# Kernel tuning notes

Measured on AMD Instinct MI355X. Metric: run time of the kernel, lower is better.

Reference implementation:

```python
import math
import jax, jax.numpy as jnp
from jax import lax
import numpy as np

D_MODEL = 1024
BATCH = 8
SEQ = 2048
DEPTH = 2
DEC_BATCH = 128
DEC_SEQ = 4

N_HEADS = 4
HEAD_DIM = 128
MIX_W = N_HEADS * HEAD_DIM
N_BRANCH = 3
CONV_W = 4
FFN_CONV_W = 3
D_FF = 2816
CHUNK = 64
EPS = 1e-6
IN_SPLITS = (3 * MIX_W, MIX_W, N_HEADS, N_HEADS,
             MIX_W, MIX_W, MIX_W, MIX_W, N_HEADS, N_HEADS,
             MIX_W, MIX_W, MIX_W, MIX_W,
             N_BRANCH * D_MODEL)
N_IN = sum(IN_SPLITS)


def _rmsnorm(x, g):
    xf = x.astype(jnp.float32)
    return (xf * lax.rsqrt(jnp.mean(xf * xf, -1, keepdims=True) + EPS) * g).astype(x.dtype)


def _group_rmsnorm(t, g):
    B, L, _ = t.shape
    th = t.reshape(B, L, N_HEADS, HEAD_DIM)
    th = th * lax.rsqrt(jnp.mean(th * th, -1, keepdims=True) + EPS)
    return th.reshape(B, L, MIX_W) * g.astype(jnp.float32)


def _l2norm(t):
    return t * lax.rsqrt(jnp.sum(t * t, -1, keepdims=True) + EPS)


def _heads(t):
    B, L, _ = t.shape
    return t.astype(jnp.float32).reshape(B, L, N_HEADS, HEAD_DIM).transpose(0, 2, 1, 3)


def _merge(t):
    B, H, L, D = t.shape
    return t.transpose(0, 2, 1, 3).reshape(B, L, H * D)


def _chunk_len(L):
    return CHUNK if L % CHUNK == 0 else L


def _to_chunks(t, c):
    B, H, L = t.shape[:3]
    return jnp.moveaxis(t.reshape(B, H, L // c, c, *t.shape[3:]), 2, 0)


def _from_chunks(t):
    Nc, B, H, c = t.shape[:4]
    return jnp.moveaxis(t, 0, 2).reshape(B, H, Nc * c, *t.shape[4:])


def _causal_conv(x, buf, w):
    W = w.shape[0]
    L = x.shape[1]
    xp = jnp.concatenate([buf.astype(x.dtype), x], axis=1)
    y = sum(w[j] * xp[:, j:j + L] for j in range(W))
    return y, xp[:, L:]


def _gated_delta(q, k, v, beta, g, S0):
    c = _chunk_len(q.shape[2])
    causal = jnp.tril(jnp.ones((c, c), bool))
    strict = jnp.tril(jnp.ones((c, c), bool), -1)
    eye = jnp.eye(c, dtype=jnp.float32)

    def step(S, inp):
        qc, kc, vc, bc, gc = inp
        G = jnp.cumsum(gc, -1)
        decay = jnp.exp(jnp.where(causal, G[..., :, None] - G[..., None, :], -jnp.inf))
        A = jnp.where(strict, bc[..., None] * decay * jnp.einsum('bhtd,bhsd->bhts', kc, kc), 0.0)
        eG = jnp.exp(G)[..., None]
        rhs = bc[..., None] * (vc - eG * jnp.einsum('bhtd,bhde->bhte', kc, S))
        u = lax.linalg.triangular_solve(eye + A, rhs, left_side=True, lower=True)
        qk = jnp.einsum('bhtd,bhsd->bhts', qc, kc) * decay
        o = eG * jnp.einsum('bhtd,bhde->bhte', qc, S) + jnp.einsum('bhts,bhse->bhte', qk, u)
        wl = jnp.exp(G[..., -1:] - G)[..., None]
        S_new = jnp.exp(G[..., -1])[..., None, None] * S + jnp.einsum('bhsd,bhse->bhde', kc * wl, u)
        return S_new, o

    S, o = lax.scan(step, S0, tuple(_to_chunks(t, c) for t in (q, k, v, beta, g)))
    return _from_chunks(o), S


def _mlstm(q, k, v, ig, lf, C0, n0, m0):
    c = _chunk_len(q.shape[2])
    causal = jnp.tril(jnp.ones((c, c), bool))

    def step(carry, inp):
        C, n, m = carry
        qc, kc, vc, ic, fc = inp
        F = jnp.cumsum(fc, -1)
        logD = jnp.where(causal, F[..., :, None] - F[..., None, :] + ic[..., None, :], -jnp.inf)
        b = F + m[..., None]
        mt = jnp.maximum(b, jnp.max(logD, -1))
        s = jnp.einsum('bhtd,bhsd->bhts', qc, kc) * jnp.exp(logD - mt[..., None])
        inter = jnp.exp(b - mt)
        num = jnp.einsum('bhts,bhse->bhte', s, vc) + inter[..., None] * jnp.einsum('bhtd,bhde->bhte', qc, C)
        den = jnp.sum(s, -1) + inter * jnp.einsum('bhtd,bhd->bht', qc, n)
        h = num / jnp.maximum(jnp.abs(den), jnp.exp(-mt))[..., None]
        m_new = mt[..., -1]
        wl = jnp.exp(F[..., -1:] - F + ic - m_new[..., None])
        d0 = jnp.exp(F[..., -1] + m - m_new)
        C_new = d0[..., None, None] * C + jnp.einsum('bhsd,bhse->bhde', kc * wl[..., None], vc)
        n_new = d0[..., None] * n + jnp.einsum('bhs,bhsd->bhd', wl, kc)
        return (C_new, n_new, m_new), h

    state, h = lax.scan(step, (C0, n0, m0), tuple(_to_chunks(t, c) for t in (q, k, v, ig, lf)))
    return _from_chunks(h), state


def _hgrn2(q, k, lg, i, S0):
    c = _chunk_len(q.shape[2])
    causal = jnp.tril(jnp.ones((c, c), bool))[..., None]

    def step(S, inp):
        qc, kc, lgc, ic = inp
        G = jnp.cumsum(lgc, axis=2)
        decay = jnp.exp(jnp.where(causal, G[:, :, :, None, :] - G[:, :, None, :, :], -jnp.inf))
        A = jnp.einsum('bhtsd,bhsd->bhts', qc[:, :, :, None, :] * decay, kc)
        o = jnp.einsum('bhtd,bhde->bhte', qc * jnp.exp(G), S) + jnp.einsum('bhts,bhse->bhte', A, ic)
        S_new = jnp.exp(G[:, :, -1])[..., None] * S + jnp.einsum('bhsd,bhse->bhde', kc * jnp.exp(G[:, :, -1:] - G), ic)
        return S_new, o

    S, o = lax.scan(step, S0, tuple(_to_chunks(t, c) for t in (q, k, lg, i)))
    return _from_chunks(o), S


def _layer(x, gdn_S, gdn_conv, m_C, m_n, m_m, h_S, ffn_conv,
           ln_mix, w_in, gdn_conv_w, gdn_A_log, gdn_dt_bias, gdn_norm,
           m_ibias, m_fbias, m_norm, lb, hgrn_norm, w_br, w_out,
           ln_ffn, w_up, ffn_conv_w, ffn_conv_b, w_down):
    f32 = jnp.float32
    B, L, _ = x.shape
    h = _rmsnorm(x, ln_mix)
    proj = h @ w_in
    (g_qkv, g_z, g_b, g_a, m_q, m_k, m_v, m_o, m_i, m_f,
     h_q, h_f, h_i, h_g, br_gate) = jnp.split(proj, np.cumsum(IN_SPLITS)[:-1].tolist(), axis=-1)

    g_qkv, gdn_conv_new = _causal_conv(g_qkv, gdn_conv, gdn_conv_w)
    gq, gk, gv = jnp.split(jax.nn.silu(g_qkv.astype(f32)), 3, axis=-1)
    gq = _l2norm(_heads(gq)) * HEAD_DIM ** -0.5
    gk = _l2norm(_heads(gk))
    beta = jax.nn.sigmoid(g_b.astype(f32)).transpose(0, 2, 1)
    g_log = (-jnp.exp(gdn_A_log.astype(f32)) * jax.nn.softplus(g_a.astype(f32) + gdn_dt_bias)).transpose(0, 2, 1)
    o, gdn_S_new = _gated_delta(gq, gk, _heads(gv), beta, g_log, gdn_S.astype(f32))
    o_gdn = _group_rmsnorm(_merge(o), gdn_norm) * jax.nn.silu(g_z.astype(f32))

    ig = (m_i.astype(f32) + m_ibias).transpose(0, 2, 1)
    lf = jax.nn.log_sigmoid(m_f.astype(f32) + m_fbias).transpose(0, 2, 1)
    hm, (m_C_new, m_n_new, m_m_new) = _mlstm(_heads(m_q), _heads(m_k) * HEAD_DIM ** -0.5, _heads(m_v),
                                             ig, lf, m_C.astype(f32), m_n.astype(f32), m_m.astype(f32))
    o_m = _group_rmsnorm(_merge(hm), m_norm) * jax.nn.sigmoid(m_o.astype(f32))

    fg = lb + (1.0 - lb) * jax.nn.sigmoid(h_f.astype(f32))
    ho, h_S_new = _hgrn2(_heads(jax.nn.silu(h_q.astype(f32))), _heads(1.0 - fg), _heads(jnp.log(fg)),
                         _heads(h_i), h_S.astype(f32))
    o_h = _group_rmsnorm(_merge(ho), hgrn_norm) * jax.nn.silu(h_g.astype(f32))

    outs = jnp.stack([o_gdn, o_m, o_h], axis=0).astype(x.dtype)
    br = jnp.einsum('nblc,ncd->blnd', outs, w_br)
    gate = jax.nn.sigmoid(br_gate.reshape(B, L, N_BRANCH, D_MODEL))
    x = x + (jnp.sum(gate * br, axis=2) @ w_out).astype(x.dtype)

    u = _rmsnorm(x, ln_ffn) @ w_up
    u, ffn_conv_new = _causal_conv(u, ffn_conv, ffn_conv_w)
    ua, ub = jnp.split(u + ffn_conv_b, 2, axis=-1)
    x = x + ((jax.nn.silu(ua) * ub) @ w_down).astype(x.dtype)

    dt = x.dtype
    new = (gdn_S_new.astype(dt), gdn_conv_new.astype(dt), m_C_new.astype(dt), m_n_new.astype(dt),
           m_m_new.astype(dt), h_S_new.astype(dt), ffn_conv_new.astype(dt))
    return x, new


def _trunk(x, gdn_S, gdn_conv, m_C, m_n, m_m, h_S, ffn_conv,
           ln_mix, w_in, gdn_conv_w, gdn_A_log, gdn_dt_bias, gdn_norm,
           m_ibias, m_fbias, m_norm, hgrn_lb, hgrn_norm, w_br, w_out,
           ln_ffn, w_up, ffn_conv_w, ffn_conv_b, w_down, ln_final):
    lb_all = jnp.cumsum(jax.nn.softmax(hgrn_lb.astype(jnp.float32), axis=0), axis=0)
    lb_all = lb_all - lb_all[0]
    per_layer = []
    for l in range(DEPTH):
        x, st = _layer(x, gdn_S[l], gdn_conv[l], m_C[l], m_n[l], m_m[l], h_S[l], ffn_conv[l],
                       ln_mix[l], w_in[l], gdn_conv_w[l], gdn_A_log[l], gdn_dt_bias[l], gdn_norm[l],
                       m_ibias[l], m_fbias[l], m_norm[l], lb_all[l], hgrn_norm[l], w_br[l], w_out[l],
                       ln_ffn[l], w_up[l], ffn_conv_w[l], ffn_conv_b[l], w_down[l])
        per_layer.append(st)
    stacked = tuple(jnp.stack(s, axis=0) for s in zip(*per_layer))
    return _rmsnorm(x, ln_final), stacked


def setup_inputs(seed: int = 0) -> dict:
    key = jax.random.key(seed)
    ks = jax.random.split(key, 32)
    f32 = jnp.float32
    H, Dh = N_HEADS, HEAD_DIM

    def nrm(k, shape, s):
        return jax.random.normal(k, shape, f32) * s

    dt = jnp.exp(jax.random.uniform(ks[12], (DEPTH, H), f32) * (math.log(0.1) - math.log(0.001)) + math.log(0.001))
    return {
        'x_prompt': nrm(ks[0], (BATCH, SEQ, D_MODEL), 1.0),
        'x_sample': nrm(ks[1], (DEC_BATCH, DEC_SEQ, D_MODEL), 1.0),
        'state_gdn_S': nrm(ks[2], (DEPTH, DEC_BATCH, H, Dh, Dh), 0.05),
        'state_gdn_conv': nrm(ks[3], (DEPTH, DEC_BATCH, CONV_W - 1, 3 * MIX_W), 1.0),
        'state_mlstm_C': nrm(ks[4], (DEPTH, DEC_BATCH, H, Dh, Dh), 0.05),
        'state_mlstm_n': nrm(ks[5], (DEPTH, DEC_BATCH, H, Dh), 0.1),
        'state_mlstm_m': nrm(ks[6], (DEPTH, DEC_BATCH, H), 1.0),
        'state_hgrn_S': nrm(ks[7], (DEPTH, DEC_BATCH, H, Dh, Dh), 0.5),
        'state_ffn_conv': nrm(ks[8], (DEPTH, DEC_BATCH, FFN_CONV_W - 1, 2 * D_FF), 1.0),
        'ln_mix': 1.0 + nrm(ks[9], (DEPTH, D_MODEL), 0.02),
        'w_in': nrm(ks[10], (DEPTH, D_MODEL, N_IN), D_MODEL ** -0.5),
        'gdn_conv_w': nrm(ks[11], (DEPTH, CONV_W, 3 * MIX_W), CONV_W ** -0.5),
        'gdn_A_log': jnp.log(jax.random.uniform(ks[13], (DEPTH, H), f32, 1.0, 16.0)),
        'gdn_dt_bias': dt + jnp.log(-jnp.expm1(-dt)),
        'gdn_norm': 1.0 + nrm(ks[14], (DEPTH, MIX_W), 0.02),
        'm_ibias': nrm(ks[15], (DEPTH, H), 0.1),
        'm_fbias': 3.0 + 3.0 * jax.random.uniform(ks[16], (DEPTH, H), f32),
# ... rest of the reference not shown
```

## Files before the change

kernel.hip:

```cpp
#include <hip/hip_runtime.h>
#include <hip/hip_cooperative_groups.h>
#include <cstdio>
namespace cg = cooperative_groups;
namespace pg8 {
#define PG8_LAS __attribute__((address_space(3)))
typedef unsigned short bf16_t;
typedef short bf16x8 __attribute__((ext_vector_type(8)));
typedef float f32x4 __attribute__((ext_vector_type(4)));
typedef unsigned u32x4 __attribute__((ext_vector_type(4)));
constexpr int BM = 256, BK = 64, HALF = 128, HTB = HALF * BK * 2  , STAGE_BYTES = 8 * HTB, NXCD = 8, WGM = 8;

__host__ __device__ __forceinline__ int lds_byte(int r, int c) { const int st = (r >> 4) * 2 + (c >> 5), rr = r & 15, cc = c & 31, ob = rr * 64 + cc * 2; return st * 1024 + (ob ^ (((ob >> 9) & 1) << 5)); }
__host__ __device__ __forceinline__ void stage_rc(int b, int& R, int& C) { const int st = b / 1024, sb = b % 1024, swz = sb ^ (((sb >> 9) & 1) << 5); R = (st >> 1) * 16 + swz / 64; C = (st & 1) * 32 + (swz % 64) / 2; }
__host__ __device__ __forceinline__ int perm32(int rho) { const int n = rho >> 4, i = rho & 15; return 8 * (i >> 2) + 4 * n + (i & 3); }

struct Unit { int pm, pn; };
struct Gemm { const bf16_t* A; const bf16_t* Bt; int M, N, K; };

struct StaticOrder {
    int nM, nN, nwg, G, c;
    __host__ __device__ void init(int M, int N, int G_, int c_) { nM = M / BM; nN = N / BM; nwg = nM * nN; G = G_; c = c_; }
    __host__ __device__ bool next(int i, Unit& u) const {
        const long L = (long)i * G + c; if (L >= nwg) return false;
        int wgid = (int)L; { const int q = nwg / NXCD, r = nwg % NXCD, xcd = wgid % NXCD, off = wgid / NXCD; wgid = (xcd < r ? xcd * (q + 1) : r * (q + 1) + (xcd - r) * q) + off; }
// ... 184 lines not shown
constexpr float QSCALE = 0.08838834764831845f;

constexpr size_t O_Y = 0;
constexpr size_t O_P_GS = (size_t)MT * DM;
constexpr size_t O_P_GC = O_P_GS + (size_t)2 * 8 * 4 * 128 * 128;
constexpr size_t O_P_MC = O_P_GC + (size_t)2 * 8 * 3 * 1536;
constexpr size_t O_P_MN = O_P_MC + (size_t)2 * 8 * 4 * 128 * 128;
constexpr size_t O_P_MM = O_P_MN + (size_t)2 * 8 * 4 * 128;
constexpr size_t O_P_HS = O_P_MM + (size_t)2 * 8 * 4;
constexpr size_t O_P_FC = O_P_HS + (size_t)2 * 8 * 4 * 128 * 128;
constexpr size_t O_S_GS = O_P_FC + (size_t)2 * 8 * 2 * 5632;
constexpr size_t O_S_GC = O_S_GS + (size_t)2 * 128 * 4 * 128 * 128;
constexpr size_t O_S_MC = O_S_GC + (size_t)2 * 128 * 3 * 1536;
constexpr size_t O_S_MN = O_S_MC + (size_t)2 * 128 * 4 * 128 * 128;
constexpr size_t O_S_MM = O_S_MN + (size_t)2 * 128 * 4 * 128;
constexpr size_t O_S_HS = O_S_MM + (size_t)2 * 128 * 4;
constexpr size_t O_S_FC = O_S_HS + (size_t)2 * 128 * 4 * 128 * 128;
constexpr size_t O_END  = O_S_FC + (size_t)2 * 128 * 2 * 5632;

constexpr size_t W_WIN = 0;
constexpr size_t W_WBR = W_WIN + (size_t)N1 * 1024 * 2;
constexpr size_t W_WOUT = W_WBR + (size_t)3 * 1024 * 512 * 2;
constexpr size_t W_WUP = W_WOUT + (size_t)1024 * 1024 * 2;
constexpr size_t W_WDN = W_WUP + (size_t)NUP * 1024 * 2;
constexpr size_t W_HBF = W_WDN + (size_t)1024 * DFF * 2;
constexpr size_t W_PROJ = W_HBF + (size_t)MT * 1024 * 2;
constexpr size_t W_ACT = W_PROJ + (size_t)MT * NUP * 2;
constexpr size_t W_OUTS = W_PROJ + (size_t)MT * N1 * 2;
constexpr size_t W_GATES = W_OUTS + (size_t)3 * MT * 512 * 2;
constexpr size_t W_DEN = W_GATES + (size_t)MT * 16 * 4;
constexpr size_t W_MT = W_DEN + (size_t)MT * 4 * 4;
constexpr size_t W_BAR = W_MT + (size_t)MT * 4 * 4;
constexpr size_t W_END = W_BAR + 16384;

constexpr int LDS_BYTES = 131072 + 16;

struct Params { const float* in[28]; float* out; unsigned char* ws; };
enum { I_XP = 0, I_XS, I_SGS, I_SGC, I_SMC, I_SMN, I_SMM, I_SHS, I_SFC, I_LNMIX, I_WIN, I_GCW, I_ALOG, I_DTB, I_GNORM, I_MIB, I_MFB, I_MNORM, I_HLB, I_HNORM,
       I_WBR, I_WOUT, I_LNFFN, I_WUP, I_FCW, I_FCB, I_WDN, I_LNF };

typedef const float* const __attribute__((address_space(4))) * kargp_t;
__device__ __forceinline__ const float* argp(int i) { kargp_t kp = (kargp_t)__builtin_amdgcn_kernarg_segment_ptr(); asm volatile("" : "+s"(i)); return kp[i]; }
__device__ __forceinline__ int bidx() { int b = (int)blockIdx.x; asm volatile("" : "+s"(b)); return b; }
__device__ __forceinline__ int gdim() { int g = (int)gridDim.x; asm volatile("" : "+s"(g)); return g; }
#define PIN(i) argp(i)
#define POUT ((float*)argp(28))
#define PWS ((unsigned char*)argp(29))
__device__ __forceinline__ float bf2f(bf16_t b) { return __uint_as_float(((unsigned)b) << 16); }
__device__ __forceinline__ float bflo(unsigned u) { return __uint_as_float(u << 16); }
__device__ __forceinline__ float bfhi(unsigned u) { return __uint_as_float(u & 0xffff0000u); }
__device__ __forceinline__ bf16_t f2bf(float f) { return (bf16_t)(pg8::cvt_pk_bf16(f, 0.f) & 0xffffu); }
__device__ __forceinline__ float sigm(float x) { return __builtin_amdgcn_rcpf(1.f + __expf(-x)); }
__device__ __forceinline__ float silu(float x) { return x * sigm(x); }
template <int CTRL> __device__ __forceinline__ float dppf(float x) { return __builtin_bit_cast(float, __builtin_amdgcn_update_dpp(0, __builtin_bit_cast(int, x), CTRL, 0xf, 0xf, true)); }
__device__ __forceinline__ float grp_sum8(float x) { x += dppf<0xB1>(x); x += dppf<0x4E>(x); x += dppf<0x141>(x); return x; }
__device__ __forceinline__ float grp_sum16(float x) { x = grp_sum8(x); x += dppf<0x140>(x); return x; }
__device__ __forceinline__ float wave_sum(float x) { x = grp_sum16(x); x += __shfl_xor(x, 16); x += __shfl_xor(x, 32); return x; }
template <int T> __device__ __forceinline__ float grp_sum(float x) { if constexpr (T == 16) return grp_sum16(x); else return grp_sum8(x); }

__device__ __forceinline__ int win_srccol(int n0) { const int blk = n0 >> 9, r = n0 & 511; int base;
    if (blk < 4) base = blk * 512; else if (blk < 8) base = 2056 + (blk - 4) * 512; else if (blk < 12) base = 4112 + (blk - 8) * 512; else base = 6160 + (blk - 12) * 512;
    return base + r; }
__device__ __forceinline__ void conv_T(const float* __restrict__ src, int ld, bf16_t* __restrict__ dst, int K, int N, bool winmap, float* tile, int& tcount) {
    int tid_ = threadIdx.x; asm volatile("" : "+v"(tid_)); const int tid = tid_, ntn = N / 64, ntiles = ntn * (K / 64);
    for (int t = bidx() - (tcount % gdim()); t < ntiles; t += gdim()) {
        if (t < 0) continue;
        const int tn = t % ntn, tk = t / ntn, n0 = tn * 64, k0 = tk * 64, sc0 = winmap ? win_srccol(n0) : n0;
        __syncthreads();
        { const int kk = tid >> 4, n4 = (tid & 15) * 4;
#pragma unroll
          for (int pp = 0; pp < 2; ++pp) { const float4 v = *(const float4*)(src + (size_t)(k0 + kk + 32 * pp) * ld + sc0 + n4); float* tp = tile + (kk + 32 * pp) * 65 + n4; tp[0] = v.x; tp[1] = v.y; tp[2] = v.z; tp[3] = v.w; } }
        __syncthreads();
        { const int n = tid >> 3, k8 = (tid & 7) * 8; float f[8];
#pragma unroll
          for (int i = 0; i < 8; ++i) f[i] = tile[(k8 + i) * 65 + n];
          u32x4_t o; o[0] = pg8::cvt_pk_bf16(f[0], f[1]); o[1] = pg8::cvt_pk_bf16(f[2], f[3]); o[2] = pg8::cvt_pk_bf16(f[4], f[5]); o[3] = pg8::cvt_pk_bf16(f[6], f[7]);
          *(u32x4_t*)(dst + (size_t)(n0 + n) * K + k0 + k8) = o; }
    }
    tcount += ntiles;
}

__device__ __forceinline__ void phase_rmsnorm(const Params& p, int l, const float* xa, const float* xb, const float* __restrict__ gw, bf16_t* __restrict__ hout, bool do_gates, float* sm) {
    int tid_ = threadIdx.x; asm volatile("" : "+v"(tid_)); const int tid = tid_, lane = tid & 63, w = tid >> 6;
    float* wgT = sm;
    if (do_gates) {
        const float* win = PIN(I_WIN) + (size_t)l * 1024 * NIN;
        __syncthreads();
        for (int i = tid; i < 16 * 1024; i += 512) { const int k = i >> 4, j = i & 15; const int gc = j < 8 ? 2048 + j : 4104 + (j - 8); wgT[j * 1024 + k] = win[(size_t)k * NIN + gc]; }
        __syncthreads();
    }
    float4 g4[4];
#pragma unroll
    for (int i = 0; i < 4; ++i) g4[i] = *(const float4*)(gw + lane * 4 + 256 * i);
    for (int row = bidx() * 8 + w; row < MT; row += gdim() * 8) {
        const float* xr = row < MP ? xa + (size_t)row * DM : xb + (size_t)(row - MP) * DM;
        float4 v[4]; float ss = 0.f;
#pragma unroll
        for (int i = 0; i < 4; ++i) { v[i] = *(const float4*)(xr + lane * 4 + 256 * i); ss += v[i].x * v[i].x + v[i].y * v[i].y + v[i].z * v[i].z + v[i].w * v[i].w; }
        ss = wave_sum(ss);
        const float rstd = rsqrtf(ss * (1.f / 1024.f) + EPS);
#pragma unroll
        for (int i = 0; i < 4; ++i) { v[i].x *= rstd * g4[i].x; v[i].y *= rstd * g4[i].y; v[i].z *= rstd * g4[i].z; v[i].w *= rstd * g4[i].w;
            u32x2_t o; o[0] = pg8::cvt_pk_bf16(v[i].x, v[i].y); o[1] = pg8::cvt_pk_bf16(v[i].z, v[i].w);
            *(u32x2_t*)(hout + (size_t)row * DM + lane * 4 + 256 * i) = o; }
        if (do_gates) {
            float mine = 0.f;
#pragma unroll
            for (int j = 0; j < 16; ++j) { float a = 0.f;
#pragma unroll
                for (int i = 0; i < 4; ++i) { const float4 wv = *(const float4*)(wgT + j * 1024 + lane * 4 + 256 * i); a += v[i].x * wv.x + v[i].y * wv.y + v[i].z * wv.z + v[i].w * wv.w; }
// ... 9 lines not shown
}

struct EpiProj {
    static constexpr bool PERM = true, AFTER_DRAIN = false;
    bf16_t* O; int ldc; int actmode;
    __device__ __forceinline__ void operator()(const f32x4 (&acc)[2][2][4][2], const pg8::Unit& u, int wr, int wc, int fr, int fq) const {
        const int row0 = u.pm * 256 + wr * 64 + fr, col0 = u.pn * 256 + wc * 32 + 8 * fq;
        int act = 0;
        if (actmode) { const int pn = u.pn; act = (pn >= 24 || pn == 14 || pn == 15) ? 2 : ((pn == 6 || pn == 7 || pn == 16 || pn == 17 || pn == 22 || pn == 23) ? 1 : 0); }
#pragma unroll
        for (int ai = 0; ai < 2; ++ai)
#pragma unroll
            for (int m = 0; m < 4; ++m) { bf16_t* rowp = O + (size_t)(row0 + ai * 128 + m * 16) * ldc + col0;
#pragma unroll
                for (int bj = 0; bj < 2; ++bj) { float v[8];
#pragma unroll
                    for (int i = 0; i < 4; ++i) { v[i] = acc[ai][bj][m][0][i]; v[4 + i] = acc[ai][bj][m][1][i]; }
                    if (act == 1) {
#pragma unroll
                        for (int i = 0; i < 8; ++i) v[i] = silu(v[i]); }
                    else if (act == 2) {
#pragma unroll
                        for (int i = 0; i < 8; ++i) v[i] = sigm(v[i]); }
                    u32x4_t o; o[0] = pg8::cvt_pk_bf16(v[0], v[1]); o[1] = pg8::cvt_pk_bf16(v[2], v[3]); o[2] = pg8::cvt_pk_bf16(v[4], v[5]); o[3] = pg8::cvt_pk_bf16(v[6], v[7]);
                    *(u32x4_t*)(rowp + bj * 128) = o; } }
    }
};
struct EpiMerge {
    static constexpr bool PERM = true, AFTER_DRAIN = false;
    const bf16_t* G; bf16_t* Mx; int first;
    __device__ __forceinline__ void operator()(const f32x4 (&acc)[2][2][4][2], const pg8::Unit& u, int wr, int wc, int fr, int fq) const {
        const int row0 = u.pm * 256 + wr * 64 + fr, col0 = u.pn * 256 + wc * 32 + 8 * fq;
#pragma unroll
        for (int ai = 0; ai < 2; ++ai)
#pragma unroll
            for (int m = 0; m < 4; ++m) { const size_t row = (size_t)(row0 + ai * 128 + m * 16);
#pragma unroll
                for (int bj = 0; bj < 2; ++bj) { const int col = col0 + bj * 128;
                    const u32x4_t g = *(const u32x4_t*)(G + row * N1 + col); float v[8];
#pragma unroll
                    for (int i = 0; i < 4; ++i) { v[i] = acc[ai][bj][m][0][i]; v[4 + i] = acc[ai][bj][m][1][i]; }
#pragma unroll
                    for (int i = 0; i < 4; ++i) { v[2 * i] *= bflo(g[i]); v[2 * i + 1] *= bfhi(g[i]); }
                    bf16_t* mp = Mx + row * DM + col;
                    if (!first) { const u32x4_t o = *(const u32x4_t*)mp;
#pragma unroll
                        for (int i = 0; i < 4; ++i) { v[2 * i] += bflo(o[i]); v[2 * i + 1] += bfhi(o[i]); } }
                    u32x4_t o; o[0] = pg8::cvt_pk_bf16(v[0], v[1]); o[1] = pg8::cvt_pk_bf16(v[2], v[3]); o[2] = pg8::cvt_pk_bf16(v[4], v[5]); o[3] = pg8::cvt_pk_bf16(v[6], v[7]);
                    *(u32x4_t*)mp = o; } }
    }
};
struct EpiResid {
    static constexpr bool PERM = false, AFTER_DRAIN = false;
    float* X;
    __device__ __forceinline__ void operator()(const f32x4 (&acc)[2][2][4][2], const pg8::Unit& u, int wr, int wc, int fr, int fq) const {
        const int row0 = u.pm * 256 + wr * 64 + fr, col0 = u.pn * 256 + wc * 32 + 4 * fq;
#pragma unroll
        for (int ai = 0; ai < 2; ++ai)
#pragma unroll
            for (int m = 0; m < 4; ++m) { float* rowp = X + (size_t)(row0 + ai * 128 + m * 16) * DM + col0;
#pragma unroll
                for (int bj = 0; bj < 2; ++bj)
#pragma unroll
                    for (int n = 0; n < 2; ++n) { f32x4* q = (f32x4*)(rowp + bj * 128 + n * 16); *q = *q + acc[ai][bj][m][n]; } }
    }
};
__device__ __forceinline__ void phase_gdnprep(const Params& p, int l) {
    int tid_ = threadIdx.x; asm volatile("" : "+v"(tid_)); const int tid = tid_, j = tid & 15;
    const bf16_t* proj = (const bf16_t*)(PWS + W_PROJ);
    bf16_t* qkd = (bf16_t*)(PWS + W_HBF); bf16_t* vd = (bf16_t*)(PWS + W_OUTS);
    const float* cw = PIN(I_GCW) + (size_t)l * 4 * 1536; const float* cst = PIN(I_SGC) + (size_t)l * NBS * 3 * 1536;
    const int ngroups = MT * 12;
    for (int gid = bidx() * 32 + (tid >> 4); gid < ngroups; gid += gdim() * 32) {
        const int r = gid / 12, part = gid - r * 12, col = part * 128 + 8 * j;
        const bool samp = r >= MP; const int t = samp ? ((r - MP) & 3) : (r & (SEQ - 1)), b2 = samp ? ((r - MP) >> 2) : 0;
        float y[8];
#pragma unroll
        for (int i = 0; i < 8; ++i) y[i] = 0.f;
#pragma unroll
        for (int jj = 0; jj < 4; ++jj) { const int tt = t - 3 + jj; float x[8];
            if (tt >= 0) { const u32x4_t raw = *(const u32x4_t*)(proj + (size_t)(r - 3 + jj) * N1 + col);
#pragma unroll
                for (int i = 0; i < 4; ++i) { x[2 * i] = bflo(raw[i]); x[2 * i + 1] = bfhi(raw[i]); } }
            else if (samp) { const float* cp = cst + (size_t)(b2 * 3 + 3 + tt) * 1536 + col; const float4 a0 = *(const float4*)cp, a1 = *(const float4*)(cp + 4);
                x[0] = a0.x; x[1] = a0.y; x[2] = a0.z; x[3] = a0.w; x[4] = a1.x; x[5] = a1.y; x[6] = a1.z; x[7] = a1.w; }
            else {
#pragma unroll
                for (int i = 0; i < 8; ++i) x[i] = 0.f; }
            const float4 w0 = *(const float4*)(cw + jj * 1536 + col), w1 = *(const float4*)(cw + jj * 1536 + col + 4);
            y[0] += w0.x * x[0]; y[1] += w0.y * x[1]; y[2] += w0.z * x[2]; y[3] += w0.w * x[3]; y[4] += w1.x * x[4]; y[5] += w1.y * x[5]; y[6] += w1.z * x[6]; y[7] += w1.w * x[7]; }
        float ss = 0.f;
#pragma unroll
        for (int i = 0; i < 8; ++i) { y[i] = silu(y[i]); ss += y[i] * y[i]; }
        ss = grp_sum16(ss);
        const float scl = part < 4 ? rsqrtf(ss + EPS) * QSCALE : (part < 8 ? rsqrtf(ss + EPS) : 1.f);
        u32x4_t o; o[0] = pg8::cvt_pk_bf16(y[0] * scl, y[1] * scl); o[1] = pg8::cvt_pk_bf16(y[2] * scl, y[3] * scl); o[2] = pg8::cvt_pk_bf16(y[4] * scl, y[5] * scl); o[3] = pg8::cvt_pk_bf16(y[6] * scl, y[7] * scl);
        if (part < 8) *(u32x4_t*)(qkd + (size_t)r * 1024 + col) = o; else *(u32x4_t*)(vd + (size_t)r * 512 + (col - 1024)) = o;
    }
}

typedef float f2 __attribute__((ext_vector_type(2)));
typedef float f4 __attribute__((ext_vector_type(4)));
template <int MIX>
__device__ __forceinline__ void scan_prompt_item(const Params& p, int l, int b, int h, int cgp, float* sm) {
    constexpr int T = (MIX == 0) ? 16 : 8, NG = 128 / (4 * T), NP = 2 * NG, CPW = 64 / T, CPG = 8 * CPW, TB = 32, BUFSZ = 10624, NBLK = SEQ / TB;
    int tid_ = threadIdx.x; asm volatile("" : "+v"(tid_)); const int tid = tid_, lane = tid & 63, w = tid >> 6, c = lane / T, j = lane % T;
    const int col = w * CPW + c, ecol = cgp * CPG + col;
    float* misc = sm + 2 * BUFSZ; float* gsc = misc; float* mcar = misc + 64;
    const float* gates = (const float*)(PWS + W_GATES);
    bf16_t* outp = (bf16_t*)(PWS + W_OUTS) + (size_t)MIX * MT * 512;
    const size_t rb = (size_t)b * SEQ;
    const int c8 = (tid & 31) * 8, srow = tid >> 5;
    const bf16_t* qsrc; size_t qld; const bf16_t* vsrc; size_t vld;
    if (MIX == 0) { qsrc = (const bf16_t*)(PWS + W_HBF) + rb * 1024 + (c8 < 128 ? h * 128 + c8 : 512 + h * 128 + (c8 - 128)); qld = 1024;
        vsrc = (const bf16_t*)(PWS + W_OUTS) + rb * 512 + h * 128 + cgp * 32; vld = 512; }
    else { const int base = MIX == 1 ? 2048 : 4096; qsrc = (const bf16_t*)(PWS + W_PROJ) + rb * N1 + base + (c8 < 128 ? h * 128 + c8 : 512 + h * 128 + (c8 - 128)); qld = N1;
        vsrc = (const bf16_t*)(PWS + W_PROJ) + rb * N1 + base + 1024 + h * 128 + cgp * 64; vld = N1; }
    constexpr int VPC = CPG / 8;
    const int vs = tid / VPC, vc8 = (tid % VPC) * 8; const bool vact = tid < TB * VPC;
    float lb8[8];
#pragma unroll
    for (int i = 0; i < 8; ++i) lb8[i] = 0.f;
    if (MIX == 2 && l > 0 && c8 >= 128) { const float* hl = PIN(I_HLB);
#pragma unroll
        for (int i = 0; i < 8; ++i) { const int cc = h * 128 + (c8 - 128) + i; lb8[i] = sigm(hl[512 + cc] - hl[cc]); } }
    f2 S2[NP];
#pragma unroll
    for (int i = 0; i < NP; ++i) S2[i] = (f2){0.f, 0.f};
    float nn = 0.f, okeep = 0.f;
    u32x4_t rq[2], rv; float rg0 = 0.f, rg1 = 0.f;
    rv = (u32x4_t){0u, 0u, 0u, 0u};
#define SCAN_ISSUE(t0_) do { \
        _Pragma("unroll") for (int i_ = 0; i_ < 2; ++i_) rq[i_] = *(const u32x4_t*)(qsrc + (size_t)((t0_) + srow + 16 * i_) * qld); \
        if (vact) rv = *(const u32x4_t*)(vsrc + (size_t)((t0_) + vs) * vld + vc8); \
        if (MIX != 2 && tid < TB) { const size_t r_ = rb + (t0_) + tid; rg0 = gates[r_ * 16 + (MIX == 0 ? 0 : 8) + h]; rg1 = gates[r_ * 16 + (MIX == 0 ? 4 : 12) + h]; } } while (0)
#define SCAN_FINISH(B_) do { float* qk_ = (B_); float* vv_ = (B_) + 8192; float* sc_ = (B_) + 10240; \
        _Pragma("unroll") for (int i_ = 0; i_ < 2; ++i_) { float x_[8]; \
            _Pragma("unroll") for (int e_ = 0; e_ < 4; ++e_) { x_[2 * e_] = bflo(rq[i_][e_]); x_[2 * e_ + 1] = bfhi(rq[i_][e_]); } \
            if (MIX == 2 && c8 >= 128) { _Pragma("unroll") for (int e_ = 0; e_ < 8; ++e_) x_[e_] = lb8[e_] + (1.f - lb8[e_]) * sigm(x_[e_]); } \
            float* d_ = qk_ + (srow + 16 * i_) * 256 + c8; *(f4*)d_ = (f4){x_[0], x_[1], x_[2], x_[3]}; *(f4*)(d_ + 4) = (f4){x_[4], x_[5], x_[6], x_[7]}; } \
        if (vact) { float* d_ = vv_ + vs * 64 + vc8; *(f4*)d_ = (f4){bflo(rv[0]), bfhi(rv[0]), bflo(rv[1]), bfhi(rv[1])}; *(f4*)(d_ + 4) = (f4){bflo(rv[2]), bfhi(rv[2]), bflo(rv[3]), bfhi(rv[3])}; } \
        if (MIX == 0 && tid < TB) { sc_[tid * 4] = rg0; sc_[tid * 4 + 1] = rg1; } \
        if (MIX == 1 && tid < TB) { gsc[tid * 2] = rg0; gsc[tid * 2 + 1] = rg1; } } while (0)
#define SCAN_CHAIN(B_) do { if (tid == 64) { float* sc_ = (B_) + 10240; float m_ = mcar[0]; \
            for (int s_ = 0; s_ < TB; ++s_) { const float ig_ = gsc[2 * s_], lf_ = gsc[2 * s_ + 1]; const float mn_ = fmaxf(lf_ + m_, ig_); \
                sc_[s_ * 4] = __expf(lf_ + m_ - mn_); sc_[s_ * 4 + 1] = __expf(ig_ - mn_) * QSCALE; sc_[s_ * 4 + 2] = mn_; m_ = mn_; } \
            mcar[0] = m_; } } while (0)
    if (MIX == 1 && tid == 64) mcar[0] = 0.f;
    __syncthreads();
    SCAN_ISSUE(0);
    SCAN_FINISH(sm);
    __syncthreads();
    if (MIX == 1) { SCAN_CHAIN(sm); __syncthreads(); }
#pragma unroll 1
    for (int blk = 0; blk < NBLK; ++blk) {
        const int t0 = blk * TB;
        float* B = sm + (blk & 1) * BUFSZ; float* Bn = sm + ((blk & 1) ^ 1) * BUFSZ;
        const float* qk = B; const float* vv = B + 8192; const float* sc = B + 10240; float* denp = B + 10368;
        if (blk + 1 < NBLK) SCAN_ISSUE(t0 + TB);
        f4 qa[2][NG], ka[2][NG]; float va[2], sa[2], sb[2], kda[2], qda[2];
#define SCAN_LOADOPS(slot_, s_) do { const float* qs_ = qk + (s_) * 256; \
            _Pragma("unroll") for (int g_ = 0; g_ < NG; ++g_) { qa[slot_][g_] = *(const f4*)(qs_ + g_ * 4 * T + 4 * j); ka[slot_][g_] = *(const f4*)(qs_ + 128 + g_ * 4 * T + 4 * j); } \
            va[slot_] = vv[(s_) * 64 + col]; \
            if (MIX != 2) { sa[slot_] = sc[(s_) * 4]; sb[slot_] = sc[(s_) * 4 + 1]; } \
            if (MIX == 1) { const int dn_ = 16 * w + (lane & 15); kda[slot_] = qs_[128 + dn_]; qda[slot_] = qs_[dn_]; } } while (0)
        SCAN_LOADOPS(0, 0);
#pragma unroll 1
        for (int sg = 0; sg < TB; sg += T) {
#pragma unroll
            for (int ss = 0; ss < T; ++ss) {
                const int s = sg + ss; constexpr int dummy = 0; (void)dummy;
                const int cur = ss & 1, nxt = cur ^ 1;
                SCAN_LOADOPS(nxt, (s + 1) & (TB - 1));
                __builtin_amdgcn_sched_barrier(0);
                f2 qq[NP], kk[NP];
#pragma unroll
                for (int g = 0; g < NG; ++g) { qq[2 * g] = qa[cur][g].xy; qq[2 * g + 1] = qa[cur][g].zw; kk[2 * g] = ka[cur][g].xy; kk[2 * g + 1] = ka[cur][g].zw; }
                const float v = va[cur];
                f2 oa = (f2){0.f, 0.f}, ob = (f2){0.f, 0.f};
                if (MIX == 0) {
                    const float beta = sa[cur], a = sb[cur];
                    f2 ka2 = kk[0] * S2[0], kb2 = kk[1] * S2[1];
#pragma unroll
                    for (int i = 2; i < NP; i += 2) { ka2 = kk[i] * S2[i] + ka2; kb2 = kk[i + 1] * S2[i + 1] + kb2; }
                    ka2 = ka2 + kb2;
                    const float ks = grp_sum<T>(ka2.x + ka2.y);
                    const float u = beta * (v - a * ks);
                    const f2 a2 = (f2){a, a}, u2 = (f2){u, u};
#pragma unroll
                    for (int i = 0; i < NP; i += 2) { S2[i] = S2[i] * a2 + kk[i] * u2; S2[i + 1] = S2[i + 1] * a2 + kk[i + 1] * u2; oa = qq[i] * S2[i] + oa; ob = qq[i + 1] * S2[i + 1] + ob; }
                } else if (MIX == 1) {
                    const float fp = sa[cur], ip = sb[cur], iv = ip * v;
                    const f2 f2v = (f2){fp, fp}, iv2 = (f2){iv, iv};
#pragma unroll
                    for (int i = 0; i < NP; i += 2) { S2[i] = S2[i] * f2v + kk[i] * iv2; S2[i + 1] = S2[i + 1] * f2v + kk[i + 1] * iv2; oa = qq[i] * S2[i] + oa; ob = qq[i + 1] * S2[i + 1] + ob; }
                    nn = fp * nn + ip * kda[cur]; const float dp = grp_sum16(qda[cur] * nn);
                    denp[s * 8 + w] = dp;
                } else {
                    const f2 v2 = (f2){v, v};
#pragma unroll
                    for (int i = 0; i < NP; i += 2) { S2[i] = kk[i] * (S2[i] - v2) + v2; S2[i + 1] = kk[i + 1] * (S2[i + 1] - v2) + v2; oa = qq[i] * S2[i] + oa; ob = qq[i + 1] * S2[i + 1] + ob; }
                }
                oa = oa + ob;
                const float o = grp_sum<T>(oa.x + oa.y);
                okeep = (ss == j) ? o : okeep;
            }
            outp[(rb + t0 + sg + j) * 512 + h * 128 + ecol] = f2bf(okeep);
        }
#undef SCAN_LOADOPS
        if (blk + 1 < NBLK) SCAN_FINISH(Bn);
        __syncthreads();
        if (MIX == 1) {
            if (cgp == 0 && tid < TB) { float d = 0.f;
#pragma unroll
                for (int i = 0; i < 8; ++i) d += denp[tid * 8 + i];
                const size_t r = rb + t0 + tid; ((float*)(PWS + W_DEN))[r * 4 + h] = d; ((float*)(PWS + W_MT))[r * 4 + h] = sc[tid * 4 + 2]; }
            if (blk + 1 < NBLK) SCAN_CHAIN(Bn);
            __syncthreads();
        }
    }
#undef SCAN_ISSUE
#undef SCAN_FINISH
#undef SCAN_CHAIN
    const size_t sidx = ((size_t)(l * NBP + b) * NH + h);
    float* So = POUT + (MIX == 0 ? O_P_GS : (MIX == 1 ? O_P_MC : O_P_HS)) + sidx * 16384;
#pragma unroll
    for (int g = 0; g < NG; ++g) { const int d0 = g * 4 * T + 4 * j;
        So[(size_t)(d0 + 0) * 128 + ecol] = S2[2 * g].x; So[(size_t)(d0 + 1) * 128 + ecol] = S2[2 * g].y; So[(size_t)(d0 + 2) * 128 + ecol] = S2[2 * g + 1].x; So[(size_t)(d0 + 3) * 128 + ecol] = S2[2 * g + 1].y; }
    if (MIX == 1 && cgp == 0) {
        if (lane < 16) POUT[O_P_MN + sidx * 128 + 16 * w + lane] = nn;
        if (tid == 64) POUT[O_P_MM + sidx] = mcar[0];
    }
    __syncthreads();
}

__device__ __forceinline__ void scan_sample_item(const Params& p, int l, int mix, int b, int h, float* sm) {
    int tid_ = threadIdx.x; asm volatile("" : "+v"(tid_)); const int tid = tid_, lane = tid & 63, w = tid >> 6, e = tid & 127, dg = tid >> 7;
    float* qk = sm; float* vv = sm + 1024; float* gs = sm + 1536; float* red = sm + 1600; float* dpart = sm + 1600 + 4096;
    const bf16_t* proj = (const bf16_t*)(PWS + W_PROJ);
    const float* gates = (const float*)(PWS + W_GATES);
    bf16_t* outp = (bf16_t*)(PWS + W_OUTS) + (size_t)mix * MT * 512;
    const size_t rs = (size_t)MP + (size_t)b * SSEQ;
    const size_t sidx = ((size_t)(l * NBS + b) * NH + h);
    const float* Sin = (mix == 0 ? PIN(I_SGS) : (mix == 1 ? PIN(I_SMC) : PIN(I_SHS))) + sidx * 16384;
    float S[32];
#pragma unroll
    for (int i = 0; i < 32; ++i) S[i] = Sin[(size_t)(32 * dg + i) * 128 + e];
    __syncthreads();
    for (int idx = tid; idx < 4 * 384; idx += 512) { const int s = idx / 384, ch = idx - s * 384; float val;
        if (mix == 0) { val = ch < 256 ? bf2f(((const bf16_t*)(PWS + W_HBF))[(rs + s) * 1024 + (ch >> 7) * 512 + h * 128 + (ch & 127)]) : bf2f(outp[(rs + s) * 512 + h * 128 + (ch - 256)]);
        } else if (mix == 1) { const int colx = 2048 + (ch >> 7) * 512 + h * 128 + (ch & 127); val = bf2f(proj[(rs + s) * N1 + colx]); }
        else { const int colx = 4096 + (ch >> 7) * 512 + h * 128 + (ch & 127); val = bf2f(proj[(rs + s) * N1 + colx]);
            if (ch >= 128 && ch < 256) { float lbv = 0.f; if (l > 0) { const float* hl = PIN(I_HLB); const int cc = h * 128 + (ch & 127); lbv = sigm(hl[512 + cc] - hl[cc]); } val = lbv + (1.f - lbv) * sigm(val); } }
        if (ch < 256) qk[s * 256 + ch] = val; else vv[s * 128 + ch - 256] = val; }
    if (tid < 4) { const size_t r = rs + tid;
        if (mix == 0) { gs[tid * 4] = gates[r * 16 + h]; gs[tid * 4 + 1] = gates[r * 16 + 4 + h]; }
        else if (mix == 1) { gs[tid * 4] = gates[r * 16 + 8 + h]; gs[tid * 4 + 1] = gates[r * 16 + 12 + h]; } }
    __syncthreads();
    float m = 0.f, nn = 0.f, mts[4] = {0.f, 0.f, 0.f, 0.f};
    if (mix == 1) { m = PIN(I_SMM)[sidx]; if (dg == 0) nn = PIN(I_SMN)[sidx * 128 + e]; }
#pragma unroll
    for (int s = 0; s < 4; ++s) {
        const float* qs = qk + s * 256 + 32 * dg; const float* ksp = qs + 128;
        const float v = vv[s * 128 + e];
        float po = 0.f;
        if (mix == 0) {
            const float beta = gs[s * 4], a = gs[s * 4 + 1];
            float pk = 0.f;
#pragma unroll
// ... 131 lines not shown
        for (int i = 0; i < 4; ++i) { v[i].x *= rstd * g4[i].x; v[i].y *= rstd * g4[i].y; v[i].z *= rstd * g4[i].z; v[i].w *= rstd * g4[i].w; *(float4*)(xr + lane * 4 + 256 * i) = v[i]; }
    }
}

#ifndef PHM
#define PHM 0xFFFF
#endif
#ifndef DUPB
#define DUPB 1
#endif
#ifndef DUPC
#define DUPC 1
#endif
#ifndef DUPS
#define DUPS 1
#endif
#ifndef DUPH
#define DUPH 1
#endif
#ifndef DUPY
#define DUPY 1
#endif
#ifndef DUPA
#define DUPA 1
#endif
#ifndef DUPI
#define DUPI 1
#endif
#define GSYNC() do { for (int y_ = 0; y_ < DUPY; ++y_) xcd_barrier(xb); } while (0)
__global__ void __launch_bounds__(512, 2) fwd_megakernel(Params p) {
    extern __shared__ __attribute__((aligned(16))) unsigned char shm[];
    cg::grid_group grid = cg::this_grid();
    float* smf = (float*)shm;
    PG8_LAS unsigned char* lds = (PG8_LAS unsigned char*)shm;
    int tid_ = threadIdx.x; asm volatile("" : "+v"(tid_)); const int tid = tid_;
    float* X = POUT;
    volatile XLAS unsigned* xst = (volatile XLAS unsigned*)(lds + 131072);
    if (tid == 0) { xst[0] = 0u; xst[1] = 0u; xst[2] = 0u; xst[3] = 0u; }
    __syncthreads();
    XcdBarrier xb = xcd_barrier_post((unsigned*)(PWS + W_BAR), xst);
    bool first_sync = true;
    bf16_t* hbf = (bf16_t*)(PWS + W_HBF);
    bf16_t* proj = (bf16_t*)(PWS + W_PROJ);

    for (int l = 0; l < 2; ++l) {
        const int G = gdim(), bid = bidx();
        for (int repa = 0; repa < DUPA; ++repa) { if (PHM & 1) { int tc = 0;
          conv_T(PIN(I_WIN) + (size_t)l * 1024 * NIN, NIN, (bf16_t*)(PWS + W_WIN), 1024, N1, true, smf, tc);
          for (int n = 0; n < 3; ++n) conv_T(PIN(I_WBR) + ((size_t)l * 3 + n) * 512 * 1024, 1024, (bf16_t*)(PWS + W_WBR) + (size_t)n * 1024 * 512, 512, 1024, false, smf, tc);
          conv_T(PIN(I_WOUT) + (size_t)l * 1024 * 1024, 1024, (bf16_t*)(PWS + W_WOUT), 1024, 1024, false, smf, tc);
          conv_T(PIN(I_WUP) + (size_t)l * 1024 * NUP, NUP, (bf16_t*)(PWS + W_WUP), 1024, NUP, false, smf, tc);
          conv_T(PIN(I_WDN) + (size_t)l * DFF * 1024, 1024, (bf16_t*)(PWS + W_WDN), DFF, 1024, false, smf, tc);
          __syncthreads(); }
        if (PHM & 2) { if (l == 0) {
            const float4* s0 = (const float4*)PIN(I_XP); const float4* s1 = (const float4*)PIN(I_XS); float4* d = (float4*)X;
            const size_t n0 = (size_t)MP * DM / 4, n1 = (size_t)MS * DM / 4;
            int tq_ = threadIdx.x; asm volatile("" : "+v"(tq_));
            for (size_t i = (size_t)bid * 512 + tq_; i < n0 + n1; i += (size_t)G * 512) d[i] = i < n0 ? s0[i] : s1[i - n0];
        }
        phase_rmsnorm(p, l, l == 0 ? PIN(I_XP) : X, l == 0 ? PIN(I_XS) : X + (size_t)MP * DM, PIN(I_LNMIX) + l * DM, hbf, true, smf); } }
        if (first_sync) { grid.sync(); first_sync = false; }
        else GSYNC();
        for (int rep = 0; rep < DUPB; ++rep) { pg8::Gemm g{hbf, (const bf16_t*)(PWS + W_WIN), MT, N1, 1024}; pg8::StaticOrder S; S.init(MT, N1, G, bid); EpiProj E{proj, N1, 1}; pg8::gemm_phase(lds, g, S, E); }
        GSYNC();
        phase_gdnprep(p, l);
        GSYNC();
        for (int rep = 0; rep < DUPC; ++rep) for (int it = bid; it < 256; it += G) {
            if (it < 128) scan_prompt_item<0>(p, l, (it >> 2) >> 2, (it >> 2) & 3, it & 3, smf);
            else if (it < 192) { const int q = it - 128; scan_prompt_item<1>(p, l, (q >> 1) >> 2, (q >> 1) & 3, q & 1, smf); }
            else { const int q = it - 192; scan_prompt_item<2>(p, l, (q >> 1) >> 2, (q >> 1) & 3, q & 1, smf); }
        }
        for (int rep = 0; rep < DUPS; ++rep) for (int it = bid; it < 3 * NBS * NH; it += G) { const int mix = it / (NBS * NH), r = it - mix * (NBS * NH); scan_sample_item(p, l, mix, r >> 2, r & 3, smf); }
        GSYNC();
        if (PHM & 32) phase_postnorm(p, l);
        GSYNC();
        if (PHM & 64) for (int n = 0; n < 3; ++n) { pg8::Gemm g{(const bf16_t*)(PWS + W_OUTS) + (size_t)n * MT * 512, (const bf16_t*)(PWS + W_WBR) + (size_t)n * 1024 * 512, MT, 1024, 512};
            pg8::StaticOrder S; S.init(MT, 1024, G, bid); EpiMerge E{proj + 6144 + n * 1024, hbf, n == 0}; pg8::gemm_phase(lds, g, S, E); }
        GSYNC();
        if (PHM & 128) { pg8::Gemm g{hbf, (const bf16_t*)(PWS + W_WOUT), MT, 1024, 1024}; pg8::StaticOrder S; S.init(MT, 1024, G, bid); EpiResid E{X}; pg8::gemm_phase(lds, g, S, E); }
        GSYNC();
        if (PHM & 256) phase_rmsnorm(p, l, X, X + (size_t)MP * DM, PIN(I_LNFFN) + l * DM, hbf, false, smf);
        GSYNC();
        for (int rep = 0; rep < DUPH; ++rep) { pg8::Gemm g{hbf, (const bf16_t*)(PWS + W_WUP), MT, NUP, 1024}; pg8::StaticOrder S; S.init(MT, NUP, G, bid); EpiProj E{proj, NUP, 0}; pg8::gemm_phase(lds, g, S, E); }
        GSYNC();
        for (int repi = 0; repi < DUPI; ++repi) phase_convffn(p, l);
        GSYNC();
        if (PHM & 2048) { pg8::Gemm g{(const bf16_t*)(PWS + W_ACT), (const bf16_t*)(PWS + W_WDN), MT, 1024, DFF}; pg8::StaticOrder S; S.init(MT, 1024, G, bid); EpiResid E{X}; pg8::gemm_phase(lds, g, S, E); }
        GSYNC();
    }
    if (PHM & 4096) phase_final_norm(p);
}

extern "C" void kernel_launch(void* const* d_in, const int* in_sizes, int n_in, void* d_out, int out_size, void* d_ws, size_t ws_size, hipStream_t stream) {
    static int grid_blocks = 0;
    if (grid_blocks == 0) {
        if (n_in != 28 || (size_t)out_size != O_END || ws_size < W_END) { fprintf(stderr, "kernel_launch: unexpected shapes: n_in %d out %d (want %zu) ws %zu (need %zu)\n", n_in, out_size, (size_t)O_END, ws_size, (size_t)W_END); grid_blocks = -1; return; }
        int dev = 0, cus = 0, per_cu = 0;
        hipGetDevice(&dev); hipDeviceGetAttribute(&cus, hipDeviceAttributeMultiprocessorCount, dev);
        if (hipFuncSetAttribute((const void*)fwd_megakernel, hipFuncAttributeMaxDynamicSharedMemorySize, LDS_BYTES) != hipSuccess) { fprintf(stderr, "kernel_launch: hipFuncSetAttribute failed\n"); grid_blocks = -1; return; }
        if (hipOccupancyMaxActiveBlocksPerMultiprocessor(&per_cu, (const void*)fwd_megakernel, 512, LDS_BYTES) != hipSuccess || per_cu < 1) { fprintf(stderr, "kernel_launch: occupancy query gave %d\n", per_cu); per_cu = 1; (void)hipGetLastError(); }
        grid_blocks = cus * per_cu;
    }
    if (grid_blocks < 0) return;
    if (hipMemsetAsync((unsigned char*)d_ws + W_BAR, 0, XCD_BAR_WORDS * 4, stream) != hipSuccess) { fprintf(stderr, "kernel_launch: memset of barrier words failed\n"); return; }
    Params p{};
    for (int i = 0; i < 28; ++i) p.in[i] = (const float*)d_in[i];
    p.out = (float*)d_out; p.ws = (unsigned char*)d_ws;
    void* args[] = {&p};
    hipError_t e = hipLaunchCooperativeKernel((const void*)fwd_megakernel, dim3(grid_blocks), dim3(512), args, LDS_BYTES, stream);
    if (e != hipSuccess) fprintf(stderr, "kernel_launch: cooperative launch failed: %s (grid %d)\n", hipGetErrorString(e), grid_blocks);
}
```

Before: 3.933 ms.

## Parallelize mLSTM stabiliser chain, defer scan reductions, drop initial residual copy

```diff
diff --git a/kernel.hip b/kernel.hip
--- a/kernel.hip
+++ b/kernel.hip
@@ -260,10 +260,15 @@
 __device__ __forceinline__ bf16_t f2bf(float f) { return (bf16_t)(pg8::cvt_pk_bf16(f, 0.f) & 0xffffu); }
 __device__ __forceinline__ float sigm(float x) { return __builtin_amdgcn_rcpf(1.f + __expf(-x)); }
 __device__ __forceinline__ float silu(float x) { return x * sigm(x); }
+__device__ __forceinline__ float rdlane(float x, int l) { return __builtin_bit_cast(float, __builtin_amdgcn_readlane(__builtin_bit_cast(int, x), l)); }
 template <int CTRL> __device__ __forceinline__ float dppf(float x) { return __builtin_bit_cast(float, __builtin_amdgcn_update_dpp(0, __builtin_bit_cast(int, x), CTRL, 0xf, 0xf, true)); }
 __device__ __forceinline__ float grp_sum8(float x) { x += dppf<0xB1>(x); x += dppf<0x4E>(x); x += dppf<0x141>(x); return x; }
 __device__ __forceinline__ float grp_sum16(float x) { x = grp_sum8(x); x += dppf<0x140>(x); return x; }
-__device__ __forceinline__ float wave_sum(float x) { x = grp_sum16(x); x += __shfl_xor(x, 16); x += __shfl_xor(x, 32); return x; }
+__device__ __forceinline__ float wave_sum(float x) { x = grp_sum16(x);
+    x += __builtin_bit_cast(float, __builtin_amdgcn_update_dpp(0, __builtin_bit_cast(int, x), 0x142, 0xa, 0xf, false));
+    x += __builtin_bit_cast(float, __builtin_amdgcn_update_dpp(0, __builtin_bit_cast(int, x), 0x143, 0xc, 0xf, false));
+    return rdlane(x, 63); }
+template <int CTRL> __device__ __forceinline__ float dppm(float x) { return __builtin_bit_cast(float, __builtin_amdgcn_update_dpp(__builtin_bit_cast(int, -INFINITY), __builtin_bit_cast(int, x), CTRL, 0xf, 0xf, false)); }
 template <int T> __device__ __forceinline__ float grp_sum(float x) { if constexpr (T == 16) return grp_sum16(x); else return grp_sum8(x); }
 
 __device__ __forceinline__ int win_srccol(int n0) { const int blk = n0 >> 9, r = n0 & 511; int base;
@@ -379,17 +384,18 @@
 };
 struct EpiResid {
     static constexpr bool PERM = false, AFTER_DRAIN = false;
-    float* X;
+    float* X; const float* Sa; const float* Sb;
     __device__ __forceinline__ void operator()(const f32x4 (&acc)[2][2][4][2], const pg8::Unit& u, int wr, int wc, int fr, int fq) const {
         const int row0 = u.pm * 256 + wr * 64 + fr, col0 = u.pn * 256 + wc * 32 + 4 * fq;
+        const float* S = u.pm * 256 < MP ? Sa : Sb - (size_t)MP * DM;
 #pragma unroll
         for (int ai = 0; ai < 2; ++ai)
 #pragma unroll
-            for (int m = 0; m < 4; ++m) { float* rowp = X + (size_t)(row0 + ai * 128 + m * 16) * DM + col0;
+            for (int m = 0; m < 4; ++m) { const size_t ro = (size_t)(row0 + ai * 128 + m * 16) * DM + col0;
 #pragma unroll
                 for (int bj = 0; bj < 2; ++bj)
 #pragma unroll
-                    for (int n = 0; n < 2; ++n) { f32x4* q = (f32x4*)(rowp + bj * 128 + n * 16); *q = *q + acc[ai][bj][m][n]; } }
+                    for (int n = 0; n < 2; ++n) { *(f32x4*)(X + ro + bj * 128 + n * 16) = *(const f32x4*)(S + ro + bj * 128 + n * 16) + acc[ai][bj][m][n]; } }
     }
 };
 __device__ __forceinline__ void phase_gdnprep(const Params& p, int l) {
@@ -430,7 +436,7 @@
 typedef float f4 __attribute__((ext_vector_type(4)));
 template <int MIX>
 __device__ __forceinline__ void scan_prompt_item(const Params& p, int l, int b, int h, int cgp, float* sm) {
-    constexpr int T = (MIX == 0) ? 16 : 8, NG = 128 / (4 * T), NP = 2 * NG, CPW = 64 / T, CPG = 8 * CPW, TB = 32, BUFSZ = 10624, NBLK = SEQ / TB;
+    constexpr int T = (MIX == 0) ? 16 : 8, NG = 128 / (4 * T), NP = 2 * NG, CPW = 64 / T, CPG = 8 * CPW, TB = 32, BUFSZ = 14464, NBLK = SEQ / TB;
     int tid_ = threadIdx.x; asm volatile("" : "+v"(tid_)); const int tid = tid_, lane = tid & 63, w = tid >> 6, c = lane / T, j = lane % T;
     const int col = w * CPW + c, ecol = cgp * CPG + col;
     float* misc = sm + 2 * BUFSZ; float* gsc = misc; float* mcar = misc + 64;
@@ -454,7 +460,7 @@
     f2 S2[NP];
 #pragma unroll
     for (int i = 0; i < NP; ++i) S2[i] = (f2){0.f, 0.f};
-    float nn = 0.f, okeep = 0.f;
+    float nn = 0.f, okeep = 0.f, oprev = 0.f;
     u32x4_t rq[2], rv; float rg0 = 0.f, rg1 = 0.f;
     rv = (u32x4_t){0u, 0u, 0u, 0u};
 #define SCAN_ISSUE(t0_) do { \
@@ -469,10 +475,17 @@
         if (vact) { float* d_ = vv_ + vs * 64 + vc8; *(f4*)d_ = (f4){bflo(rv[0]), bfhi(rv[0]), bflo(rv[1]), bfhi(rv[1])}; *(f4*)(d_ + 4) = (f4){bflo(rv[2]), bfhi(rv[2]), bflo(rv[3]), bfhi(rv[3])}; } \
         if (MIX == 0 && tid < TB) { sc_[tid * 4] = rg0; sc_[tid * 4 + 1] = rg1; } \
         if (MIX == 1 && tid < TB) { gsc[tid * 2] = rg0; gsc[tid * 2 + 1] = rg1; } } while (0)
-#define SCAN_CHAIN(B_) do { if (tid == 64) { float* sc_ = (B_) + 10240; float m_ = mcar[0]; \
-            for (int s_ = 0; s_ < TB; ++s_) { const float ig_ = gsc[2 * s_], lf_ = gsc[2 * s_ + 1]; const float mn_ = fmaxf(lf_ + m_, ig_); \
-                sc_[s_ * 4] = __expf(lf_ + m_ - mn_); sc_[s_ * 4 + 1] = __expf(ig_ - mn_) * QSCALE; sc_[s_ * 4 + 2] = mn_; m_ = mn_; } \
-            mcar[0] = m_; } } while (0)
+#define SCAN_CHAIN(B_) do { if (w == 1) { float* sc_ = (B_) + 10240; const int ls_ = lane & 31; const float m0_ = mcar[0]; \
+            const float ig_ = gsc[2 * ls_], lf_ = gsc[2 * ls_ + 1]; \
+            float F_ = lf_; F_ += dppf<0x111>(F_); F_ += dppf<0x112>(F_); F_ += dppf<0x114>(F_); F_ += dppf<0x118>(F_);              \
+            { const float t0_ = rdlane(F_, 15); if (lane & 16) F_ += t0_; } \
+            float P_ = ig_ - F_; P_ = fmaxf(P_, dppm<0x111>(P_)); P_ = fmaxf(P_, dppm<0x112>(P_)); P_ = fmaxf(P_, dppm<0x114>(P_)); P_ = fmaxf(P_, dppm<0x118>(P_)); \
+            { const float t1_ = rdlane(P_, 15); if (lane & 16) P_ = fmaxf(P_, t1_); } \
+            const float m_ = F_ + fmaxf(m0_, P_); \
+            float mp_ = dppf<0x111>(m_); { const float t2_ = rdlane(m_, 15); if ((lane & 15) == 0) mp_ = (lane & 16) ? t2_ : m0_; } \
+            const float mlast_ = rdlane(m_, 31); \
+            if (lane < 32) { sc_[lane * 4] = __expf(lf_ + mp_ - m_); sc_[lane * 4 + 1] = __expf(ig_ - m_) * QSCALE; sc_[lane * 4 + 2] = m_; } \
+            if (lane == 0) mcar[0] = mlast_; } } while (0)
     if (MIX == 1 && tid == 64) mcar[0] = 0.f;
     __syncthreads();
     SCAN_ISSUE(0);
@@ -521,27 +534,26 @@
                     const f2 f2v = (f2){fp, fp}, iv2 = (f2){iv, iv};
 #pragma unroll
                     for (int i = 0; i < NP; i += 2) { S2[i] = S2[i] * f2v + kk[i] * iv2; S2[i + 1] = S2[i + 1] * f2v + kk[i + 1] * iv2; oa = qq[i] * S2[i] + oa; ob = qq[i + 1] * S2[i + 1] + ob; }
-                    nn = fp * nn + ip * kda[cur]; const float dp = grp_sum16(qda[cur] * nn);
-                    denp[s * 8 + w] = dp;
+                    nn = fp * nn + ip * kda[cur];
+                    denp[s * 128 + 16 * w + (lane & 15)] = qda[cur] * nn;
                 } else {
                     const f2 v2 = (f2){v, v};
 #pragma unroll
                     for (int i = 0; i < NP; i += 2) { S2[i] = kk[i] * (S2[i] - v2) + v2; S2[i + 1] = kk[i + 1] * (S2[i + 1] - v2) + v2; oa = qq[i] * S2[i] + oa; ob = qq[i + 1] * S2[i + 1] + ob; }
                 }
-                oa = oa + ob;
-                const float o = grp_sum<T>(oa.x + oa.y);
-                okeep = (ss == j) ? o : okeep;
+                if (ss > 0) { const float o = grp_sum<T>(oprev); okeep = (ss - 1 == j) ? o : okeep; }
+                oa = oa + ob; oprev = oa.x + oa.y;
             }
+            { const float o = grp_sum<T>(oprev); okeep = (T - 1 == j) ? o : okeep; }
             outp[(rb + t0 + sg + j) * 512 + h * 128 + ecol] = f2bf(okeep);
         }
 #undef SCAN_LOADOPS
         if (blk + 1 < NBLK) SCAN_FINISH(Bn);
         __syncthreads();
         if (MIX == 1) {
-            if (cgp == 0 && tid < TB) { float d = 0.f;
-#pragma unroll
-                for (int i = 0; i < 8; ++i) d += denp[tid * 8 + i];
-                const size_t r = rb + t0 + tid; ((float*)(PWS + W_DEN))[r * 4 + h] = d; ((float*)(PWS + W_MT))[r * 4 + h] = sc[tid * 4 + 2]; }
+            if (cgp == 0) { const int sr = tid >> 4, jl = tid & 15; const f4 a0 = *(const f4*)(denp + sr * 128 + 8 * jl), a1 = *(const f4*)(denp + sr * 128 + 8 * jl + 4);
+                const float d = grp_sum16((a0.x + a0.y) + (a0.z + a0.w) + (a1.x + a1.y) + (a1.z + a1.w));
+                if (jl == 0) { const size_t r = rb + t0 + sr; ((float*)(PWS + W_DEN))[r * 4 + h] = d; ((float*)(PWS + W_MT))[r * 4 + h] = sc[sr * 4 + 2]; } }
             if (blk + 1 < NBLK) SCAN_CHAIN(Bn);
             __syncthreads();
         }
@@ -779,12 +791,7 @@
           conv_T(PIN(I_WUP) + (size_t)l * 1024 * NUP, NUP, (bf16_t*)(PWS + W_WUP), 1024, NUP, false, smf, tc);
           conv_T(PIN(I_WDN) + (size_t)l * DFF * 1024, 1024, (bf16_t*)(PWS + W_WDN), DFF, 1024, false, smf, tc);
           __syncthreads(); }
-        if (PHM & 2) { if (l == 0) {
-            const float4* s0 = (const float4*)PIN(I_XP); const float4* s1 = (const float4*)PIN(I_XS); float4* d = (float4*)X;
-            const size_t n0 = (size_t)MP * DM / 4, n1 = (size_t)MS * DM / 4;
-            int tq_ = threadIdx.x; asm volatile("" : "+v"(tq_));
-            for (size_t i = (size_t)bid * 512 + tq_; i < n0 + n1; i += (size_t)G * 512) d[i] = i < n0 ? s0[i] : s1[i - n0];
-        }
+        if (PHM & 2) {
         phase_rmsnorm(p, l, l == 0 ? PIN(I_XP) : X, l == 0 ? PIN(I_XS) : X + (size_t)MP * DM, PIN(I_LNMIX) + l * DM, hbf, true, smf); } }
         if (first_sync) { grid.sync(); first_sync = false; }
         else GSYNC();
@@ -804,7 +811,7 @@
         if (PHM & 64) for (int n = 0; n < 3; ++n) { pg8::Gemm g{(const bf16_t*)(PWS + W_OUTS) + (size_t)n * MT * 512, (const bf16_t*)(PWS + W_WBR) + (size_t)n * 1024 * 512, MT, 1024, 512};
             pg8::StaticOrder S; S.init(MT, 1024, G, bid); EpiMerge E{proj + 6144 + n * 1024, hbf, n == 0}; pg8::gemm_phase(lds, g, S, E); }
         GSYNC();
-        if (PHM & 128) { pg8::Gemm g{hbf, (const bf16_t*)(PWS + W_WOUT), MT, 1024, 1024}; pg8::StaticOrder S; S.init(MT, 1024, G, bid); EpiResid E{X}; pg8::gemm_phase(lds, g, S, E); }
+        if (PHM & 128) { pg8::Gemm g{hbf, (const bf16_t*)(PWS + W_WOUT), MT, 1024, 1024}; pg8::StaticOrder S; S.init(MT, 1024, G, bid); EpiResid E{X, l == 0 ? PIN(I_XP) : X, l == 0 ? PIN(I_XS) : X + (size_t)MP * DM}; pg8::gemm_phase(lds, g, S, E); }
         GSYNC();
         if (PHM & 256) phase_rmsnorm(p, l, X, X + (size_t)MP * DM, PIN(I_LNFFN) + l * DM, hbf, false, smf);
         GSYNC();
@@ -812,7 +819,7 @@
         GSYNC();
         for (int repi = 0; repi < DUPI; ++repi) phase_convffn(p, l);
         GSYNC();
-        if (PHM & 2048) { pg8::Gemm g{(const bf16_t*)(PWS + W_ACT), (const bf16_t*)(PWS + W_WDN), MT, 1024, DFF}; pg8::StaticOrder S; S.init(MT, 1024, G, bid); EpiResid E{X}; pg8::gemm_phase(lds, g, S, E); }
+        if (PHM & 2048) { pg8::Gemm g{(const bf16_t*)(PWS + W_ACT), (const bf16_t*)(PWS + W_WDN), MT, 1024, DFF}; pg8::StaticOrder S; S.init(MT, 1024, G, bid); EpiResid E{X, X, X + (size_t)MP * DM}; pg8::gemm_phase(lds, g, S, E); }
         GSYNC();
     }
     if (PHM & 4096) phase_final_norm(p);
```

After: 3.804 ms. -3.3%, faster.
